# Performance work log

Hardware: AMD Instinct MI355X
Metric: run time of the kernel (lower is better)

Reference implementation:

```python
"""Two-layer interleaved hybrid streaming-encoder trunk (chunk-causal, CHUNK = 64).

Layer i uses token mixer (i mod 2): layer 0 = multi-scale retention (RetNet,
chunkwise-recurrent form), layer 1 = Mamba-2 SSD mixer (grouped B/C, causal
depthwise conv, SiLU gate, chunked scan). Every layer is followed by a dense
squared-ReLU MLP. Every sub-layer uses sandwich RMSNorm:
    h = h + RMSNorm_post(sublayer(RMSNorm_pre(h))).

Inputs : x (BATCH, SEQ, D_MODEL) float32 plus per-layer parameters (stacked on a
         leading layer axis per parameter family).
Output : (BATCH, SEQ, D_MODEL).
"""
import math
import jax, jax.numpy as jnp
from jax import lax

D_MODEL = 2048
BATCH = 2
SEQ = 8192
DEPTH = 2

CHUNK = 64
N_MIXERS = 2
N_RET_LAYERS = (DEPTH + 1) // 2
N_SSD_LAYERS = DEPTH // 2
RMS_EPS = 1e-6

RET_HEAD_DK = 256
RET_HEADS = D_MODEL // RET_HEAD_DK
RET_QK = RET_HEADS * RET_HEAD_DK
RET_HEAD_DV = 2 * RET_HEAD_DK
RET_V = RET_HEADS * RET_HEAD_DV
RET_IN = 2 * RET_QK + 2 * RET_V
ROPE_BASE = 10000.0
GN_EPS = 1e-5

SSD_EXPAND = 2
SSD_D_INNER = SSD_EXPAND * D_MODEL
SSD_HEADDIM = 64
SSD_HEADS = SSD_D_INNER // SSD_HEADDIM
SSD_GROUPS = 8
SSD_HEADS_PER_GROUP = SSD_HEADS // SSD_GROUPS
SSD_STATE = 128
SSD_CONV_W = 4
SSD_CONV_DIM = SSD_D_INNER + 2 * SSD_GROUPS * SSD_STATE
SSD_IN = SSD_D_INNER + SSD_CONV_DIM + SSD_HEADS
SSD_NORM_GROUPS = SSD_GROUPS

D_FF = 4 * D_MODEL


def rms_norm(x, w):
    xf = x.astype(jnp.float32)
    y = xf * lax.rsqrt(jnp.mean(xf * xf, axis=-1, keepdims=True) + RMS_EPS)
    return (y * w.astype(jnp.float32)).astype(x.dtype)


def to_chunks(t):
    b, s = t.shape[:2]
    return jnp.moveaxis(t.reshape(b, s // CHUNK, CHUNK, *t.shape[2:]), 1, 0)


def from_chunks(t):
    t = jnp.moveaxis(t, 0, 1)
    return t.reshape(t.shape[0], t.shape[1] * t.shape[2], *t.shape[3:])


def rotary(t, pos):
    half = t.shape[-1] // 2
    inv_freq = ROPE_BASE ** (-jnp.arange(half, dtype=jnp.float32) / half)
    ang = pos.astype(jnp.float32)[:, None] * inv_freq[None, :]
    cos = jnp.cos(ang)[None, :, None, :]
    sin = jnp.sin(ang)[None, :, None, :]
    t1, t2 = t[..., :half], t[..., half:]
    return jnp.concatenate([t1 * cos - t2 * sin, t1 * sin + t2 * cos], axis=-1)


def retention_mixer(u, w_in, gn_w, w_out):
    """Multi-scale retention, chunkwise-recurrent, chunk-causal.
    Within a chunk: decay gamma^|n-m| (whole chunk visible); across chunks the
    standard RetNet recurrence R_i = gamma^B R_{i-1} + K^T (V * zeta)."""
    b, s, _ = u.shape
    f32 = jnp.float32
    proj = u @ w_in
    q, k, v, g = jnp.split(proj, [RET_QK, 2 * RET_QK, 2 * RET_QK + RET_V], axis=-1)
    pos = jnp.arange(s)
    q = rotary(q.astype(f32).reshape(b, s, RET_HEADS, RET_HEAD_DK), pos)
    k = rotary(k.astype(f32).reshape(b, s, RET_HEADS, RET_HEAD_DK), pos) * (RET_HEAD_DK ** -0.5)
    v = v.astype(f32).reshape(b, s, RET_HEADS, RET_HEAD_DV)

    log_gamma = jnp.log1p(-jnp.exp2(-5.0 - jnp.arange(RET_HEADS, dtype=f32)))
    idx = jnp.arange(CHUNK, dtype=f32)
    dist = jnp.abs(idx[:, None] - idx[None, :])
    dmat = jnp.exp(dist[None] * log_gamma[:, None, None])
    xi = jnp.exp((idx[:, None] + 1.0) * log_gamma[None, :])
    zeta = jnp.exp((CHUNK - 1.0 - idx)[:, None] * log_gamma[None, :])
    chunk_decay = jnp.exp(CHUNK * log_gamma)

    def step(state, inp):
        qc, kc, vc = inp
        scores = jnp.einsum('blhd,bmhd->bhlm', qc, kc) * dmat[None]
        inner = jnp.einsum('bhlm,bmhv->blhv', scores, vc)
        cross = jnp.einsum('blhd,bhdv->blhv', qc, state) * xi[None, :, :, None]
        state = state * chunk_decay[None, :, None, None] + jnp.einsum(
            'bmhd,bmhv->bhdv', kc * zeta[None, :, :, None], vc)
        return state, inner + cross

    state0 = jnp.zeros((b, RET_HEADS, RET_HEAD_DK, RET_HEAD_DV), f32)
    _, o = lax.scan(step, state0, (to_chunks(q), to_chunks(k), to_chunks(v)))
    o = from_chunks(o)
    mu = jnp.mean(o, axis=-1, keepdims=True)
    var = jnp.mean(jnp.square(o - mu), axis=-1, keepdims=True)
    o = ((o - mu) * lax.rsqrt(var + GN_EPS)).reshape(b, s, RET_V) * gn_w.astype(f32)
    y = jax.nn.silu(g.astype(f32)) * o
    return y.astype(u.dtype) @ w_out


def causal_depthwise_conv(t, w, bias):
    s = t.shape[1]
    width = w.shape[0]
    tp = jnp.pad(t, ((0, 0), (width - 1, 0), (0, 0)))
    out = bias[None, None, :]
    for tap in range(width):
        out = out + tp[:, tap:tap + s, :] * w[tap][None, None, :]
    return out


def ssd_mixer(u, w_in, conv_w, conv_b, dt_bias, a_log, d_skip, norm_w, w_out):
    """Mamba-2 SSD mixer with grouped B/C, chunked scan over CHUNK-frame chunks."""
    b, s, _ = u.shape
    f32 = jnp.float32
    G, R, P, N = SSD_GROUPS, SSD_HEADS_PER_GROUP, SSD_HEADDIM, SSD_STATE
    proj = u @ w_in
    z, xbc, dt = jnp.split(proj, [SSD_D_INNER, SSD_D_INNER + SSD_CONV_DIM], axis=-1)
    xbc = jax.nn.silu(causal_depthwise_conv(xbc, conv_w, conv_b))
    xs, bm, cm = jnp.split(xbc, [SSD_D_INNER, SSD_D_INNER + G * N], axis=-1)
    xs = xs.astype(f32).reshape(b, s, G, R, P)
    bm = bm.astype(f32).reshape(b, s, G, N)
    cm = cm.astype(f32).reshape(b, s, G, N)
    dt = jax.nn.softplus(dt.astype(f32) + dt_bias.astype(f32)).reshape(b, s, G, R)
    a = -jnp.exp(a_log.astype(f32)).reshape(G, R)
    da = dt * a[None, None]
    xdt = xs * dt[..., None]
    tril = jnp.tril(jnp.ones((CHUNK, CHUNK), dtype=bool))

    def step(state, inp):
        xc, ac, bc, cc = inp
        acum = jnp.cumsum(ac, axis=1)
        seg = acum[:, :, None] - acum[:, None, :]
        lmat = jnp.exp(jnp.where(tril[None, :, :, None, None], seg, -jnp.inf))
        cb = jnp.einsum('blgn,bsgn->blsg', cc, bc)
        y_diag = jnp.einsum('blsgr,bsgrp->blgrp', cb[..., None] * lmat, xc)
        y_off = jnp.einsum('blgn,bgrpn->blgrp', cc, state) * jnp.exp(acum)[..., None]
        decay_to_end = jnp.exp(acum[:, -1:] - acum)
        state = state * jnp.exp(acum[:, -1])[..., None, None] + jnp.einsum(
            'bsgn,bsgrp->bgrpn', bc, xc * decay_to_end[..., None])
        return state, y_diag + y_off

    state0 = jnp.zeros((b, G, R, P, N), f32)
    _, ys = lax.scan(step, state0, (to_chunks(xdt), to_chunks(da), to_chunks(bm), to_chunks(cm)))
    y = from_chunks(ys) + d_skip.astype(f32).reshape(G, R)[None, None, :, :, None] * xs
    y = y.reshape(b, s, SSD_D_INNER) * jax.nn.silu(z.astype(f32))
    yg = y.reshape(b, s, SSD_NORM_GROUPS, SSD_D_INNER // SSD_NORM_GROUPS)
    yg = yg * lax.rsqrt(jnp.mean(yg * yg, axis=-1, keepdims=True) + RMS_EPS)
    y = yg.reshape(b, s, SSD_D_INNER) * norm_w.astype(f32)
    return y.astype(u.dtype) @ w_out


def sq_relu_mlp(u, w_up, w_down):
    h = jax.nn.relu(u @ w_up)
    return (h * h) @ w_down


def setup_inputs(seed: int = 0) -> dict:
    key = jax.random.key(seed)
    ks = jax.random.split(key, 20)
    f32 = jnp.float32

    def nrm(k, shape, scale):
        return jax.random.normal(k, shape, f32) * scale

    def gain(k, shape):
        return 1.0 + 0.05 * jax.random.normal(k, shape, f32)

    x = jax.random.normal(ks[0], (BATCH, SEQ, D_MODEL), f32)
    norm_mix_pre = gain(ks[1], (DEPTH, D_MODEL))
    norm_mix_post = gain(ks[2], (DEPTH, D_MODEL))
    norm_ffn_pre = gain(ks[3], (DEPTH, D_MODEL))
    norm_ffn_post = gain(ks[4], (DEPTH, D_MODEL))

    ret_w_in = nrm(ks[5], (N_RET_LAYERS, D_MODEL, RET_IN), D_MODEL ** -0.5)
    ret_gn_w = gain(ks[6], (N_RET_LAYERS, RET_V))
    ret_w_out = nrm(ks[7], (N_RET_LAYERS, RET_V, D_MODEL), RET_V ** -0.5)

    ssd_w_in = nrm(ks[8], (N_SSD_LAYERS, D_MODEL, SSD_IN), D_MODEL ** -0.5)
    ssd_conv_w = nrm(ks[9], (N_SSD_LAYERS, SSD_CONV_W, SSD_CONV_DIM), SSD_CONV_W ** -0.5)
    ssd_conv_b = nrm(ks[10], (N_SSD_LAYERS, SSD_CONV_DIM), 0.02)
    dt0 = jnp.exp(jax.random.uniform(ks[11], (N_SSD_LAYERS, SSD_HEADS), f32,
                                     math.log(1e-3), math.log(1e-1)))
    ssd_dt_bias = dt0 + jnp.log(-jnp.expm1(-dt0))
    ssd_a_log = jnp.log(jax.random.uniform(ks[12], (N_SSD_LAYERS, SSD_HEADS), f32, 1.0, 16.0))
    ssd_d = gain(ks[13], (N_SSD_LAYERS, SSD_HEADS))
    ssd_norm_w = gain(ks[14], (N_SSD_LAYERS, SSD_D_INNER))
    ssd_w_out = nrm(ks[15], (N_SSD_LAYERS, SSD_D_INNER, D_MODEL), SSD_D_INNER ** -0.5)

    mlp_w_up = nrm(ks[16], (DEPTH, D_MODEL, D_FF), D_MODEL ** -0.5)
    mlp_w_down = nrm(ks[17], (DEPTH, D_FF, D_MODEL), D_FF ** -0.5)

    return {"x": x,
            "norm_mix_pre": norm_mix_pre, "norm_mix_post": norm_mix_post,
            "norm_ffn_pre": norm_ffn_pre, "norm_ffn_post": norm_ffn_post,
            "ret_w_in": ret_w_in, "ret_gn_w": ret_gn_w, "ret_w_out": ret_w_out,
            "ssd_w_in": ssd_w_in, "ssd_conv_w": ssd_conv_w, "ssd_conv_b": ssd_conv_b,
            "ssd_dt_bias": ssd_dt_bias, "ssd_a_log": ssd_a_log, "ssd_d": ssd_d,
            "ssd_norm_w": ssd_norm_w, "ssd_w_out": ssd_w_out,
            "mlp_w_up": mlp_w_up, "mlp_w_down": mlp_w_down}


def reference(x, norm_mix_pre, norm_mix_post, norm_ffn_pre, norm_ffn_post,
              ret_w_in, ret_gn_w, ret_w_out,
              ssd_w_in, ssd_conv_w, ssd_conv_b, ssd_dt_bias, ssd_a_log, ssd_d,
              ssd_norm_w, ssd_w_out, mlp_w_up, mlp_w_down):
    h = x
    for i in range(DEPTH):
        j = i // N_MIXERS
        u = rms_norm(h, norm_mix_pre[i])
        if i % N_MIXERS == 0:
            m = retention_mixer(u, ret_w_in[j], ret_gn_w[j], ret_w_out[j])
        else:
            m = ssd_mixer(u, ssd_w_in[j], ssd_conv_w[j], ssd_conv_b[j], ssd_dt_bias[j],
                          ssd_a_log[j], ssd_d[j], ssd_norm_w[j], ssd_w_out[j])
        h = h + rms_norm(m, norm_mix_post[i])
        u = rms_norm(h, norm_ffn_pre[i])
        h = h + rms_norm(sq_relu_mlp(u, mlp_w_up[i], mlp_w_down[i]), norm_ffn_post[i])
    return h
```

## Files before the change

### kernel.hip

```cpp
#include <hip/hip_runtime.h>
#include <hip/hip_cooperative_groups.h>
#include <cstdio>
namespace cg = cooperative_groups;

#define LAS __attribute__((address_space(3)))
typedef unsigned short bf16_t;
typedef short bf16x8 __attribute__((ext_vector_type(8)));
typedef short s16x4 __attribute__((ext_vector_type(4)));
typedef float f32x4 __attribute__((ext_vector_type(4)));
typedef float f32x2 __attribute__((ext_vector_type(2)));
typedef unsigned u32x4 __attribute__((ext_vector_type(4)));
typedef unsigned u32x2 __attribute__((ext_vector_type(2)));

constexpr int T = 16384, DM = 2048, SEQ = 8192;
constexpr int RIN = 12288;
constexpr int SIN = 10304, SINP = 10496;
constexpr int DFF = 8192;
constexpr int NTHREADS = 512;
constexpr int LDS_STAGE = 131072;
constexpr int LDS_BYTES = LDS_STAGE + 16;

constexpr size_t OFF_WA = 0;
constexpr size_t OFF_WB = 50331648;
constexpr size_t OFF_ACT = OFF_WB + 33554432;
constexpr size_t ACT_BYTES = 402653184;
constexpr size_t HID_BYTES = 268435456;
constexpr size_t OFF_R2 = OFF_ACT + ACT_BYTES;
constexpr size_t R2_BYTES = 134217728;
constexpr size_t OFF_ROT = OFF_R2 + 67108864;
constexpr size_t OFF_HALO = OFF_R2 + 67108864;
constexpr size_t OFF_DTV = OFF_R2 + 67108864 + 16777216;
constexpr size_t OFF_ACV = OFF_DTV + 4194304;
constexpr size_t OFF_CBG = OFF_R2;
constexpr size_t OFF_BAR = OFF_R2 + 100663296;
constexpr size_t WS_END = OFF_R2 + R2_BYTES;

__device__ __forceinline__ unsigned f2bf(float f) { unsigned u = __float_as_uint(f); return (u + 0x7fffu + ((u >> 16) & 1u)) >> 16; }
__device__ __forceinline__ unsigned pk2(float lo, float hi) { return f2bf(lo) | (f2bf(hi) << 16); }
__device__ __forceinline__ float bflo(unsigned w) { return __uint_as_float(w << 16); }
__device__ __forceinline__ float bfhi(unsigned w) { return __uint_as_float(w & 0xffff0000u); }
__device__ __forceinline__ float bf2f(bf16_t b) { return __uint_as_float(((unsigned)b) << 16); }
__device__ __forceinline__ unsigned cvt_pk_bf16(float lo, float hi) { unsigned r; asm volatile("v_cvt_pk_bf16_f32 %0, %1, %2" : "=v"(r) : "v"(lo), "v"(hi)); return r; }
__device__ __forceinline__ float wave_sum(float v) {
#pragma unroll
    for (int o = 32; o >= 1; o >>= 1) v += __shfl_xor(v, o);
    return v;
}
__device__ __forceinline__ int otid() { int t = threadIdx.x; asm volatile("" : "+v"(t)); return t; }
#define LDS_BARRIER() do { asm volatile("s_waitcnt lgkmcnt(0)" ::: "memory"); __builtin_amdgcn_s_barrier(); asm volatile("" ::: "memory"); } while (0)
__device__ __forceinline__ float silu(float x) { return x / (1.0f + __expf(-x)); }

__device__ __forceinline__ bf16x8 tr_frag(LAS unsigned char* img, int rs, int kbase, int n0, int lane) {
    const int g = lane >> 4, q = (lane & 15) >> 2, p = lane & 3;
    LAS unsigned char* a0 = img + (kbase + 8 * g + q) * rs + (n0 + 4 * p) * 2;
    s16x4 a = __builtin_amdgcn_ds_read_tr16_b64_v4i16((LAS s16x4*)a0);
    s16x4 b = __builtin_amdgcn_ds_read_tr16_b64_v4i16((LAS s16x4*)(a0 + 4 * rs));
    bf16x8 r = {a[0], a[1], a[2], a[3], b[0], b[1], b[2], b[3]};
    return r;
}

namespace pg8 {
constexpr int BM = 256, BK = 64, HALF = 128, HTB = HALF * BK * 2, STAGE_BYTES = 8 * HTB, NXCD = 8, WGM = 8;
__device__ __forceinline__ int lds_byte(int r, int c) { const int st = (r >> 4) * 2 + (c >> 5), rr = r & 15, cc = c & 31, ob = rr * 64 + cc * 2; return st * 1024 + (ob ^ (((ob >> 9) & 1) << 5)); }
__device__ __forceinline__ void stage_rc(int b, int& R, int& C) { const int st = b / 1024, sb = b % 1024, swz = sb ^ (((sb >> 9) & 1) << 5); R = (st >> 1) * 16 + swz / 64; C = (st & 1) * 32 + (swz % 64) / 2; }
__device__ __forceinline__ int perm32(int rho) { const int n = rho >> 4, i = rho & 15; return 8 * (i >> 2) + 4 * n + (i & 3); }
struct Unit { int pm, pn; };
struct Gemm { const bf16_t* A; const bf16_t* Bt; int M, N, K, lda; int kind; void* out; int ldc; const float* rot; };
struct StaticOrder {
    int nM, nN, nwg, G, c;
    __device__ void init(int M, int N, int G_, int c_) { nM = M / BM; nN = N / BM; nwg = nM * nN; G = G_; c = c_; }
    __device__ bool next(int i, Unit& u) const {
        const long L = (long)i * G + c; if (L >= nwg) return false;
        int wgid = (int)L; { const int q = nwg / NXCD, r = nwg % NXCD, xcd = wgid % NXCD, off = wgid / NXCD; wgid = (xcd < r ? xcd * (q + 1) : r * (q + 1) + (xcd - r) * q) + off; }
        const int nig = WGM * nN, gid = wgid / nig, fm = gid * WGM, gsz = (nM - fm) < WGM ? (nM - fm) : WGM;
        u.pm = fm + ((wgid % nig) % gsz); u.pn = (wgid % nig) / gsz; return true;
// ... 151 lines not shown
    constexpr int RS = 144;
    const int nnt = c.Ndst / 128, ntile = (c.K / 64) * nnt;
    const int c4 = tid & 31, kq = tid >> 5;
    f32x4 r[4];
#define CW_LOAD(u_) do { const int nt_ = (u_) % nnt, kt_ = (u_) / nnt; const int col_ = nt_ * 128 + c4 * 4; \
        const float* sp_ = c.src + (size_t)(kt_ * 64 + kq * 4) * c.Nsrc + col_; const bool ok_ = col_ < c.Nsrc; \
        _Pragma("unroll") for (int i_ = 0; i_ < 4; ++i_) r[i_] = ok_ ? *(const f32x4*)(sp_ + (size_t)i_ * c.Nsrc) : (f32x4){0.f, 0.f, 0.f, 0.f}; } while (0)
    int u = wg;
    if (u < ntile) CW_LOAD(u);
    while (u < ntile) {
#pragma unroll
        for (int e = 0; e < 4; ++e) { u32x2 w; w.x = pk2(r[0][e], r[1][e]); w.y = pk2(r[2][e], r[3][e]); *(LAS u32x2*)(lds + (c4 * 4 + e) * RS + kq * 8) = w; }
        const int un = u + G;
        if (un < ntile) CW_LOAD(un);
        LDS_BARRIER();
        {
            const int nt = u % nnt, kt = u / nnt, n0 = nt * 128;
            const bool pm = c.permq && n0 < 4096;
#pragma unroll
            for (int i = 0; i < 2; ++i) { const int idx = i * 512 + tid, row = idx >> 3, kb = idx & 7;
                const u32x4 v = *(const LAS u32x4*)(lds + row * RS + kb * 16);
                const int drow = pm ? ((n0 & ~255) + 2 * row + ((n0 >> 7) & 1)) : (n0 + row);
                *(u32x4*)(c.dst + (size_t)drow * c.K + kt * 64 + kb * 8) = v; }
        }
        LDS_BARRIER();
        u = un;
    }
#undef CW_LOAD
}

struct NormDesc { int mode; const void* m; const void* hres; void* hout; const float* wpost; const float* wpre; bf16_t* ub; int hin_bf16, hout_bf16; };
__device__ __forceinline__ void norm_pass(const NormDesc& d, int wg, int G) {
    const int tid_ = otid(); const int wave = tid_ >> 6, lane = tid_ & 63;
    for (int row = wg * 8 + wave; row < T; row += G * 8) {
        const size_t ro = (size_t)row * DM;
        float v[4][8]; float ss = 0.f;
        if (d.mode == 0) {
#pragma unroll
            for (int i = 0; i < 4; ++i) { const int c = (i * 64 + lane) * 8; const f32x4 a = *(const f32x4*)((const float*)d.m + ro + c), b = *(const f32x4*)((const float*)d.m + ro + c + 4);
#pragma unroll
                for (int e = 0; e < 4; ++e) { v[i][e] = a[e]; v[i][4 + e] = b[e]; } }
        } else {
#pragma unroll
            for (int i = 0; i < 4; ++i) { const int c = (i * 64 + lane) * 8; const u32x4 a = *(const u32x4*)((const bf16_t*)d.m + ro + c);
                v[i][0] = bflo(a.x); v[i][1] = bfhi(a.x); v[i][2] = bflo(a.y); v[i][3] = bfhi(a.y); v[i][4] = bflo(a.z); v[i][5] = bfhi(a.z); v[i][6] = bflo(a.w); v[i][7] = bfhi(a.w); }
        }
#pragma unroll
        for (int i = 0; i < 4; ++i)
#pragma unroll
            for (int e = 0; e < 8; ++e) ss += v[i][e] * v[i][e];
        ss = wave_sum(ss);
        const float r = rsqrtf(ss * (1.0f / DM) + 1e-6f);
        float r2 = r;
        if (d.mode != 0) {
            float s2 = 0.f;
#pragma unroll
            for (int i = 0; i < 4; ++i) { const int c = (i * 64 + lane) * 8;
                const f32x4 w0 = *(const f32x4*)(d.wpost + c), w1 = *(const f32x4*)(d.wpost + c + 4);
                f32x4 h0, h1;
                if (d.hin_bf16) { const u32x4 hv = *(const u32x4*)((const bf16_t*)d.hres + ro + c); h0[0] = bflo(hv.x); h0[1] = bfhi(hv.x); h0[2] = bflo(hv.y); h0[3] = bfhi(hv.y); h1[0] = bflo(hv.z); h1[1] = bfhi(hv.z); h1[2] = bflo(hv.w); h1[3] = bfhi(hv.w); }
                else { h0 = *(const f32x4*)((const float*)d.hres + ro + c); h1 = *(const f32x4*)((const float*)d.hres + ro + c + 4); }
                f32x4 o0, o1;
#pragma unroll
                for (int e = 0; e < 4; ++e) { o0[e] = h0[e] + v[i][e] * r * w0[e]; o1[e] = h1[e] + v[i][4 + e] * r * w1[e]; v[i][e] = o0[e]; v[i][4 + e] = o1[e]; s2 += o0[e] * o0[e] + o1[e] * o1[e]; }
                if (d.hout_bf16) { u32x4 hw; hw.x = pk2(o0[0], o0[1]); hw.y = pk2(o0[2], o0[3]); hw.z = pk2(o1[0], o1[1]); hw.w = pk2(o1[2], o1[3]); *(u32x4*)((bf16_t*)d.hout + ro + c) = hw; }
                else { *(f32x4*)((float*)d.hout + ro + c) = o0; *(f32x4*)((float*)d.hout + ro + c + 4) = o1; } }
            if (d.mode == 1) { s2 = wave_sum(s2); r2 = rsqrtf(s2 * (1.0f / DM) + 1e-6f); }
        }
        if (d.mode != 2) {
#pragma unroll
            for (int i = 0; i < 4; ++i) { const int c = (i * 64 + lane) * 8;
                const f32x4 w0 = *(const f32x4*)(d.wpre + c), w1 = *(const f32x4*)(d.wpre + c + 4);
                u32x4 o; o.x = pk2(v[i][0] * r2 * w0[0], v[i][1] * r2 * w0[1]); o.y = pk2(v[i][2] * r2 * w0[2], v[i][3] * r2 * w0[3]);
                o.z = pk2(v[i][4] * r2 * w1[0], v[i][5] * r2 * w1[1]); o.w = pk2(v[i][6] * r2 * w1[2], v[i][7] * r2 * w1[3]);
                *(u32x4*)(d.ub + ro + c) = o; }
        }
    }
}

__device__ __forceinline__ void rot_table(float* rot, int wg, int G) {
    for (int e = wg * NTHREADS + otid(); e < SEQ * 128; e += G * NTHREADS) {
        const int pos = e >> 7, jf = e & 127;
        const float inv = exp2f(-(float)jf * (13.287712379549449f / 128.0f));
        const float ang = (float)pos * inv;
        const double a = (double)ang; const double k = rint(a * 0.15915494309189535); const float rf = (float)(a - k * 6.283185307179586);
        f32x2 cs; cs.x = cosf(rf); cs.y = sinf(rf);
        *(f32x2*)(rot + 2 * (size_t)e) = cs;
    }
}

__device__ __forceinline__ void ret_pre(const bf16_t* proj, bf16_t* Pg, LAS unsigned char* lds, int wg, int G) {
    const int tid = otid(), lane = tid & 63, wid = __builtin_amdgcn_readfirstlane(tid >> 6), fr = lane & 15, fq = lane >> 4;
    constexpr int QS = 528;
    LAS unsigned char* Qs = lds; LAS unsigned char* Ks = lds + 33792;
    const int lm = wid >> 1, c2 = wid & 1;
    u32x4 rq[4], rk[4];
    int u = wg;
    if (u < 2048) {
        const bf16_t* qb = proj + (size_t)((u >> 3) * 64) * RIN + (u & 7) * 256;
#pragma unroll
        for (int i = 0; i < 4; ++i) { const int idx = i * 512 + tid, row = idx >> 5, ch = idx & 31; rq[i] = *(const u32x4*)(qb + (size_t)row * RIN + ch * 8); rk[i] = *(const u32x4*)(qb + 2048 + (size_t)row * RIN + ch * 8); }
    }
    for (; u < 2048; u += G) {
        const int h = u & 7, t0 = (u >> 3) * 64;
#pragma unroll
        for (int i = 0; i < 4; ++i) { const int idx = i * 512 + tid, row = idx >> 5, ch = idx & 31; *(LAS u32x4*)(Qs + row * QS + ch * 16) = rq[i]; *(LAS u32x4*)(Ks + row * QS + ch * 16) = rk[i]; }
        LDS_BARRIER();
        const int un = u + G;
// ... 95 lines not shown
                for (int j = 0; j < 4; ++j) { const int l = lm * 16 + fq * 4 + j; ob[(size_t)l * RIN] = (bf16_t)f2bf(aI[j] + (aX0[j] + aX1[j]) * xi[j]); }
            }
#pragma unroll
            for (int a = 0; a < 2; ++a)
#pragma unroll
                for (int cc = 0; cc < 2; ++cc) accS[a][cc] *= cdecay;
#pragma unroll
            for (int ks = 0; ks < 2; ++ks) {
                const bf16x8 ad0 = tr_frag(Ks, QS, ks * 32, (wid * 2 + 0) * 16, lane);
                const bf16x8 ad1 = tr_frag(Ks, QS, ks * 32, (wid * 2 + 1) * 16, lane);
                const bf16x8 bv0 = tr_frag(Vz, VS, ks * 32, 0, lane);
                const bf16x8 bv1 = tr_frag(Vz, VS, ks * 32, 16, lane);
                accS[0][0] = __builtin_amdgcn_mfma_f32_16x16x32_bf16(ad0, bv0, accS[0][0], 0, 0, 0);
                accS[0][1] = __builtin_amdgcn_mfma_f32_16x16x32_bf16(ad0, bv1, accS[0][1], 0, 0, 0);
                accS[1][0] = __builtin_amdgcn_mfma_f32_16x16x32_bf16(ad1, bv0, accS[1][0], 0, 0, 0);
                accS[1][1] = __builtin_amdgcn_mfma_f32_16x16x32_bf16(ad1, bv1, accS[1][1], 0, 0, 0);
            }
#pragma unroll
            for (int a = 0; a < 2; ++a)
#pragma unroll
                for (int cc = 0; cc < 2; ++cc) {
                    u32x2 w; w.x = pk2(accS[a][cc][0], accS[a][cc][1]); w.y = pk2(accS[a][cc][2], accS[a][cc][3]);
                    *(LAS u32x2*)(Stn + (cc * 16 + fr) * QS + ((wid * 2 + a) * 16 + fq * 4) * 2) = w;
                }
            LDS_BARRIER();
          }
        }
#undef RET_LOAD
    }
}

__device__ __forceinline__ void ret_gn(bf16_t* proj, const float* gnw, int wg, int G) {
    const int tid_ = otid(); const int wave = tid_ >> 6, lane = tid_ & 63;
    for (int pair = wg * 8 + wave; pair < T * 8; pair += G * 8) {
        const int t = pair >> 3, h = pair & 7;
        bf16_t* op = proj + (size_t)t * RIN + 4096 + h * 512 + lane * 8;
        bf16_t* gp = op + 4096;
        const u32x4 ov = *(const u32x4*)op, gv = *(const u32x4*)gp;
        float o[8] = {bflo(ov.x), bfhi(ov.x), bflo(ov.y), bfhi(ov.y), bflo(ov.z), bfhi(ov.z), bflo(ov.w), bfhi(ov.w)};
        float g[8] = {bflo(gv.x), bfhi(gv.x), bflo(gv.y), bfhi(gv.y), bflo(gv.z), bfhi(gv.z), bflo(gv.w), bfhi(gv.w)};
        float s = 0.f;
#pragma unroll
        for (int e = 0; e < 8; ++e) s += o[e];
        const float mu = wave_sum(s) * (1.0f / 512.0f);
        float q = 0.f;
#pragma unroll
        for (int e = 0; e < 8; ++e) { o[e] -= mu; q += o[e] * o[e]; }
        const float rstd = rsqrtf(wave_sum(q) * (1.0f / 512.0f) + 1e-5f);
        const f32x4 w0 = *(const f32x4*)(gnw + h * 512 + lane * 8), w1 = *(const f32x4*)(gnw + h * 512 + lane * 8 + 4);
        float y[8];
#pragma unroll
        for (int e = 0; e < 8; ++e) y[e] = silu(g[e]) * (o[e] * rstd) * (e < 4 ? w0[e & 3] : w1[e & 3]);
        u32x4 w; w.x = pk2(y[0], y[1]); w.y = pk2(y[2], y[3]); w.z = pk2(y[4], y[5]); w.w = pk2(y[6], y[7]);
        *(u32x4*)gp = w;
    }
}

__device__ __forceinline__ void ssd_pre(const bf16_t* proj, bf16_t* halo, float* dtv, float* acv, const float* dt_bias, const float* a_log, int wg, int G) {
    const int tid = otid();
    const int gt = wg * NTHREADS + tid, gs = G * NTHREADS;
    for (int e = gt; e < 256 * 3 * 768; e += gs) {
        const int oc = e % 768, r = (e / 768) % 3, ck = e / (768 * 3);
        const u32x4 v = *(const u32x4*)(proj + (size_t)(ck * 64 + 61 + r) * SINP + 4096 + oc * 8);
        *(u32x4*)(halo + ((size_t)ck * 3 + r) * 6144 + oc * 8) = v;
    }
    const int wave = tid >> 6, lane = tid & 63;
    for (int task = wg * 8 + wave; task < 256 * 64; task += G * 8) {
        const int ck = task >> 6, hd = task & 63;
        const float x = bf2f(proj[(size_t)(ck * 64 + lane) * SINP + 10240 + hd]) + dt_bias[hd];
        const float dt = x > 20.f ? x : log1pf(expf(x));
        float sa = dt * (-expf(a_log[hd]));
#pragma unroll
        for (int o = 1; o < 64; o <<= 1) { const float tt = __shfl_up(sa, o); if (lane >= o) sa += tt; }
        dtv[(size_t)task * 64 + lane] = dt; acv[(size_t)task * 64 + lane] = sa;
    }
}
__device__ __forceinline__ void ssd_conv(bf16_t* proj, const bf16_t* halo, const float* cw, const float* cb, int wg, int G) {
    const int gt = wg * NTHREADS + otid(), gs = G * NTHREADS;
    for (int e = gt; e < 256 * 768; e += gs) {
        const int oc = e % 768, ck = e / 768, col = oc * 8;
        float w[4][8], bias[8];
#pragma unroll
        for (int tp = 0; tp < 4; ++tp) { const f32x4 a = *(const f32x4*)(cw + tp * 6144 + col), b = *(const f32x4*)(cw + tp * 6144 + col + 4);
#pragma unroll
            for (int i = 0; i < 4; ++i) { w[tp][i] = a[i]; w[tp][4 + i] = b[i]; } }
        { const f32x4 a = *(const f32x4*)(cb + col), b = *(const f32x4*)(cb + col + 4);
#pragma unroll
            for (int i = 0; i < 4; ++i) { bias[i] = a[i]; bias[4 + i] = b[i]; } }
        float p3[8], p2[8], p1[8];
        if ((ck & 127) == 0) {
#pragma unroll
            for (int i = 0; i < 8; ++i) { p3[i] = 0.f; p2[i] = 0.f; p1[i] = 0.f; }
        } else {
            const bf16_t* hp = halo + ((size_t)(ck - 1) * 3) * 6144 + col;
            const u32x4 a = *(const u32x4*)hp, b = *(const u32x4*)(hp + 6144), c = *(const u32x4*)(hp + 2 * 6144);
            p3[0] = bflo(a.x); p3[1] = bfhi(a.x); p3[2] = bflo(a.y); p3[3] = bfhi(a.y); p3[4] = bflo(a.z); p3[5] = bfhi(a.z); p3[6] = bflo(a.w); p3[7] = bfhi(a.w);
            p2[0] = bflo(b.x); p2[1] = bfhi(b.x); p2[2] = bflo(b.y); p2[3] = bfhi(b.y); p2[4] = bflo(b.z); p2[5] = bfhi(b.z); p2[6] = bflo(b.w); p2[7] = bfhi(b.w);
            p1[0] = bflo(c.x); p1[1] = bfhi(c.x); p1[2] = bflo(c.y); p1[3] = bfhi(c.y); p1[4] = bflo(c.z); p1[5] = bfhi(c.z); p1[6] = bflo(c.w); p1[7] = bfhi(c.w);
        }
        bf16_t* rp = proj + (size_t)(ck * 64) * SINP + 4096 + col;
        for (int r = 0; r < 64; ++r) {
            const u32x4 xv = *(const u32x4*)(rp + (size_t)r * SINP);
            float x[8] = {bflo(xv.x), bfhi(xv.x), bflo(xv.y), bfhi(xv.y), bflo(xv.z), bfhi(xv.z), bflo(xv.w), bfhi(xv.w)};
            float y[8];
#pragma unroll
            for (int i = 0; i < 8; ++i) { const float s = bias[i] + w[0][i] * p3[i] + w[1][i] * p2[i] + w[2][i] * p1[i] + w[3][i] * x[i]; y[i] = silu(s); p3[i] = p2[i]; p2[i] = p1[i]; p1[i] = x[i]; }
            u32x4 o; o.x = pk2(y[0], y[1]); o.y = pk2(y[2], y[3]); o.z = pk2(y[4], y[5]); o.w = pk2(y[6], y[7]);
            *(u32x4*)(rp + (size_t)r * SINP) = o;
        }
    }
}

__device__ __forceinline__ void ssd_cb(const bf16_t* proj, bf16_t* CBg, LAS unsigned char* lds, int wg, int G) {
    const int tid = otid(), lane = tid & 63, wid = __builtin_amdgcn_readfirstlane(tid >> 6), fr = lane & 15, fq = lane >> 4;
    constexpr int CS = 272;
    LAS unsigned char* Cs = lds; LAS unsigned char* Bs = lds + 17408;
    const int lm = wid >> 1, c2 = wid & 1;
    u32x4 rc[2], rb[2];
    int u = wg;
    if (u < 2048) {
        const bf16_t* bb = proj + (size_t)((u >> 3) * 64) * SINP + 8192 + (u & 7) * 128;
#pragma unroll
        for (int i = 0; i < 2; ++i) { const int idx = i * 512 + tid, row = idx >> 4, ch = idx & 15; rb[i] = *(const u32x4*)(bb + (size_t)row * SINP + ch * 8); rc[i] = *(const u32x4*)(bb + 1024 + (size_t)row * SINP + ch * 8); }
    }
    for (; u < 2048; u += G) {
        const int g = u & 7, t0 = (u >> 3) * 64;
#pragma unroll
        for (int i = 0; i < 2; ++i) { const int idx = i * 512 + tid, row = idx >> 4, ch = idx & 15; *(LAS u32x4*)(Cs + row * CS + ch * 16) = rc[i]; *(LAS u32x4*)(Bs + row * CS + ch * 16) = rb[i]; }
        LDS_BARRIER();
        const int un = u + G;
        if (un < 2048) {
            const bf16_t* bb = proj + (size_t)((un >> 3) * 64) * SINP + 8192 + (un & 7) * 128;
#pragma unroll
            for (int i = 0; i < 2; ++i) { const int idx = i * 512 + tid, row = idx >> 4, ch = idx & 15; rb[i] = *(const u32x4*)(bb + (size_t)row * SINP + ch * 8); rc[i] = *(const u32x4*)(bb + 1024 + (size_t)row * SINP + ch * 8); }
        }
        f32x4 aW0 = {0.f, 0.f, 0.f, 0.f}, aW1 = {0.f, 0.f, 0.f, 0.f};
#pragma unroll
        for (int ks = 0; ks < 4; ++ks) {
            const bf16x8 a = *(const LAS bf16x8*)(Cs + (lm * 16 + fr) * CS + ks * 64 + fq * 16);
            const bf16x8 b0 = *(const LAS bf16x8*)(Bs + ((c2 * 2 + 0) * 16 + fr) * CS + ks * 64 + fq * 16);
            const bf16x8 b1 = *(const LAS bf16x8*)(Bs + ((c2 * 2 + 1) * 16 + fr) * CS + ks * 64 + fq * 16);
// ... 89 lines not shown
            {
                const int pc = c2 * 16 + fr;
                bf16_t* ob = xb + (size_t)(c * 64) * SINP + pc;
#pragma unroll
                for (int j = 0; j < 4; ++j) { const int l = lm * 16 + fq * 4 + j;
                    const float xv = bf2f(*(const LAS bf16_t*)(Xs + l * XS + pc * 2)), zv = bf2f(*(const LAS bf16_t*)(Zs + l * XS + pc * 2));
                    const float y = aD[j] + (aY0[j] + aY1[j]) * expf(al[j]) + dsk * xv;
                    ob[(size_t)l * SINP] = (bf16_t)f2bf(y * silu(zv)); }
            }
            const float sdec = expf(atot);
            accT[0] *= sdec; accT[1] *= sdec;
#pragma unroll
            for (int ks = 0; ks < 2; ++ks) {
                const bf16x8 an_ = tr_frag(Bs, CS, ks * 32, wid * 16, lane);
                const bf16x8 bp0 = tr_frag(Xw, XS, ks * 32, 0, lane);
                const bf16x8 bp1 = tr_frag(Xw, XS, ks * 32, 16, lane);
                accT[0] = __builtin_amdgcn_mfma_f32_16x16x32_bf16(an_, bp0, accT[0], 0, 0, 0);
                accT[1] = __builtin_amdgcn_mfma_f32_16x16x32_bf16(an_, bp1, accT[1], 0, 0, 0);
            }
#pragma unroll
            for (int pi = 0; pi < 2; ++pi) {
                u32x2 w; w.x = pk2(accT[pi][0], accT[pi][1]); w.y = pk2(accT[pi][2], accT[pi][3]);
                *(LAS u32x2*)(Stn + (pi * 16 + fr) * CS + (wid * 16 + fq * 4) * 2) = w;
            }
            LDS_BARRIER();
          }
        }
#undef SSD_PREFETCH
    }
}

__device__ __forceinline__ void ssd_norm(bf16_t* proj, const float* nw, int wg, int G) {
    const int tid_ = otid(); const int wave = tid_ >> 6, lane = tid_ & 63;
    for (int pair = wg * 8 + wave; pair < T * 8; pair += G * 8) {
        const int t = pair >> 3, gr = pair & 7;
        bf16_t* yp = proj + (size_t)t * SINP + 4096 + gr * 512 + lane * 8;
        const u32x4 yv = *(const u32x4*)yp;
        float y[8] = {bflo(yv.x), bfhi(yv.x), bflo(yv.y), bfhi(yv.y), bflo(yv.z), bfhi(yv.z), bflo(yv.w), bfhi(yv.w)};
        float q = 0.f;
#pragma unroll
        for (int e = 0; e < 8; ++e) q += y[e] * y[e];
        const float r = rsqrtf(wave_sum(q) * (1.0f / 512.0f) + 1e-6f);
        const f32x4 w0 = *(const f32x4*)(nw + gr * 512 + lane * 8), w1 = *(const f32x4*)(nw + gr * 512 + lane * 8 + 4);
        u32x4 w; w.x = pk2(y[0] * r * w0[0], y[1] * r * w0[1]); w.y = pk2(y[2] * r * w0[2], y[3] * r * w0[3]);
        w.z = pk2(y[4] * r * w1[0], y[5] * r * w1[1]); w.w = pk2(y[6] * r * w1[2], y[7] * r * w1[3]);
        *(u32x4*)yp = w;
    }
}


#define XB_TMO      128
#define XB_XCNT(j)  (256  + 64 * (j))
#define XB_XSUB(j)  (1280 + 64 * (j))
#define XB_XGEN(j)  (2304 + 64 * (j))
#define XB_TOP      3328
#define XB_TOPGEN   3392
#define XCD_BAR_WORDS 3456
#define XB_SPIN_CAP (1u << 18)
__device__ __forceinline__ unsigned xb_ld(unsigned* p)              { return __hip_atomic_load(p, __ATOMIC_RELAXED, __HIP_MEMORY_SCOPE_AGENT); }
__device__ __forceinline__ unsigned xb_add(unsigned* p, unsigned v) { return __hip_atomic_fetch_add(p, v, __ATOMIC_RELAXED, __HIP_MEMORY_SCOPE_AGENT); }
__device__ __forceinline__ unsigned xb_xcc_id() { return (unsigned)__builtin_amdgcn_s_getreg((3 << 11) | 20) & 0xFu; }
#define XB_SPIN(cond, bar) do { unsigned _sp = 0; while (cond) { __builtin_amdgcn_s_sleep(1); \
    if ((++_sp & 255u) == 0u) { if (xb_ld(&(bar)[XB_TMO])) break; if (_sp > XB_SPIN_CAP) { atomicAdd(&(bar)[XB_TMO], 1u); break; } } } } while (0)
struct XcdBarrier { unsigned* bar; unsigned x; volatile LAS unsigned* st; };
__device__ __forceinline__ XcdBarrier xcd_barrier_post(unsigned* bar, volatile LAS unsigned* st) {
    XcdBarrier b; b.bar = bar; b.x = xb_xcc_id(); b.st = st;
    if (threadIdx.x == 0) (void)xb_add(&bar[XB_XCNT(b.x)], 1u);
    return b;
}
__device__ __forceinline__ void xcd_barrier_complete(unsigned* bar, unsigned x, unsigned& nloc, unsigned& nx) {
    const unsigned G = gridDim.x * gridDim.y * gridDim.z;
    unsigned sum, cnt, mine, sp = 0u;
    for (;;) {
        sum = 0u; cnt = 0u; mine = 0u;
#pragma unroll
        for (unsigned j = 0; j < 16; ++j) { const unsigned c = xb_ld(&bar[XB_XCNT(j)]); sum += c; cnt += (c > 0u) ? 1u : 0u; mine = (j == x) ? c : mine; }
        if (sum == G) break;
        __builtin_amdgcn_s_sleep(1);
        if ((++sp & 255u) == 0u) { if (xb_ld(&bar[XB_TMO])) break; if (sp > XB_SPIN_CAP) { atomicAdd(&bar[XB_TMO], 1u); break; } }
    }
    nloc = mine > 0u ? mine : 1u; nx = cnt > 0u ? cnt : 1u;
}
// ... 118 lines not shown
```

Measured before the change: 5.120 ms.

## Batch rows in norm passes and conv loop, use native bf16 convert

Replaces the software round-to-nearest bf16 conversion with compiler-native vector bf16 conversion (the hardware packed-convert instruction), and drops the volatile asm so the scheduler can reorder it. The RMSNorm, group-norm and SSD norm passes now process several rows per wave, issuing all global loads before the dependent reductions. The causal conv loop prefetches eight rows at a time. The aim is more memory-level parallelism and fewer ALU ops in these bandwidth-bound elementwise passes, at the cost of higher register pressure.

```diff
diff --git a/kernel.hip b/kernel.hip
--- a/kernel.hip
+++ b/kernel.hip
@@ -35,12 +35,13 @@
 constexpr size_t OFF_BAR = OFF_R2 + 100663296;
 constexpr size_t WS_END = OFF_R2 + R2_BYTES;
 
-__device__ __forceinline__ unsigned f2bf(float f) { unsigned u = __float_as_uint(f); return (u + 0x7fffu + ((u >> 16) & 1u)) >> 16; }
-__device__ __forceinline__ unsigned pk2(float lo, float hi) { return f2bf(lo) | (f2bf(hi) << 16); }
+typedef __bf16 bf16x2v __attribute__((ext_vector_type(2)));
+__device__ __forceinline__ unsigned cvt_pk_bf16(float lo, float hi) { const f32x2 v = {lo, hi}; const bf16x2v b = __builtin_convertvector(v, bf16x2v); return __builtin_bit_cast(unsigned, b); }
+__device__ __forceinline__ unsigned pk2(float lo, float hi) { return cvt_pk_bf16(lo, hi); }
+__device__ __forceinline__ unsigned f2bf(float f) { return (unsigned)__builtin_bit_cast(unsigned short, (__bf16)f); }
 __device__ __forceinline__ float bflo(unsigned w) { return __uint_as_float(w << 16); }
 __device__ __forceinline__ float bfhi(unsigned w) { return __uint_as_float(w & 0xffff0000u); }
 __device__ __forceinline__ float bf2f(bf16_t b) { return __uint_as_float(((unsigned)b) << 16); }
-__device__ __forceinline__ unsigned cvt_pk_bf16(float lo, float hi) { unsigned r; asm volatile("v_cvt_pk_bf16_f32 %0, %1, %2" : "=v"(r) : "v"(lo), "v"(hi)); return r; }
 __device__ __forceinline__ float wave_sum(float v) {
 #pragma unroll
     for (int o = 32; o >= 1; o >>= 1) v += __shfl_xor(v, o);
@@ -258,48 +259,69 @@
 struct NormDesc { int mode; const void* m; const void* hres; void* hout; const float* wpost; const float* wpre; bf16_t* ub; int hin_bf16, hout_bf16; };
 __device__ __forceinline__ void norm_pass(const NormDesc& d, int wg, int G) {
     const int tid_ = otid(); const int wave = tid_ >> 6, lane = tid_ & 63;
-    for (int row = wg * 8 + wave; row < T; row += G * 8) {
-        const size_t ro = (size_t)row * DM;
-        float v[4][8]; float ss = 0.f;
-        if (d.mode == 0) {
-#pragma unroll
-            for (int i = 0; i < 4; ++i) { const int c = (i * 64 + lane) * 8; const f32x4 a = *(const f32x4*)((const float*)d.m + ro + c), b = *(const f32x4*)((const float*)d.m + ro + c + 4);
-#pragma unroll
-                for (int e = 0; e < 4; ++e) { v[i][e] = a[e]; v[i][4 + e] = b[e]; } }
-        } else {
-#pragma unroll
-            for (int i = 0; i < 4; ++i) { const int c = (i * 64 + lane) * 8; const u32x4 a = *(const u32x4*)((const bf16_t*)d.m + ro + c);
-                v[i][0] = bflo(a.x); v[i][1] = bfhi(a.x); v[i][2] = bflo(a.y); v[i][3] = bfhi(a.y); v[i][4] = bflo(a.z); v[i][5] = bfhi(a.z); v[i][6] = bflo(a.w); v[i][7] = bfhi(a.w); }
-        }
-#pragma unroll
-        for (int i = 0; i < 4; ++i)
-#pragma unroll
-            for (int e = 0; e < 8; ++e) ss += v[i][e] * v[i][e];
-        ss = wave_sum(ss);
-        const float r = rsqrtf(ss * (1.0f / DM) + 1e-6f);
-        float r2 = r;
+    constexpr int NR = 2;
+    for (int row0 = (wg * 8 + wave) * NR; row0 < T; row0 += G * 8 * NR) {
+        float v[NR][4][8]; float ss[NR], r[NR], r2[NR];
+#pragma unroll
+        for (int q = 0; q < NR; ++q) {
+            const size_t ro = (size_t)(row0 + q) * DM;
+            if (d.mode == 0) {
+#pragma unroll
+                for (int i = 0; i < 4; ++i) { const int c = (i * 64 + lane) * 8; const f32x4 a = *(const f32x4*)((const float*)d.m + ro + c), b = *(const f32x4*)((const float*)d.m + ro + c + 4);
+#pragma unroll
+                    for (int e = 0; e < 4; ++e) { v[q][i][e] = a[e]; v[q][i][4 + e] = b[e]; } }
+            } else {
+#pragma unroll
+                for (int i = 0; i < 4; ++i) { const int c = (i * 64 + lane) * 8; const u32x4 a = *(const u32x4*)((const bf16_t*)d.m + ro + c);
+                    v[q][i][0] = bflo(a.x); v[q][i][1] = bfhi(a.x); v[q][i][2] = bflo(a.y); v[q][i][3] = bfhi(a.y); v[q][i][4] = bflo(a.z); v[q][i][5] = bfhi(a.z); v[q][i][6] = bflo(a.w); v[q][i][7] = bfhi(a.w); }
+            }
+        }
+#pragma unroll
+        for (int q = 0; q < NR; ++q) {
+            float s = 0.f;
+#pragma unroll
+            for (int i = 0; i < 4; ++i)
+#pragma unroll
+                for (int e = 0; e < 8; ++e) s += v[q][i][e] * v[q][i][e];
+            ss[q] = s;
+        }
+#pragma unroll
+        for (int q = 0; q < NR; ++q) { ss[q] = wave_sum(ss[q]); r[q] = rsqrtf(ss[q] * (1.0f / DM) + 1e-6f); r2[q] = r[q]; }
         if (d.mode != 0) {
-            float s2 = 0.f;
-#pragma unroll
-            for (int i = 0; i < 4; ++i) { const int c = (i * 64 + lane) * 8;
-                const f32x4 w0 = *(const f32x4*)(d.wpost + c), w1 = *(const f32x4*)(d.wpost + c + 4);
-                f32x4 h0, h1;
-                if (d.hin_bf16) { const u32x4 hv = *(const u32x4*)((const bf16_t*)d.hres + ro + c); h0[0] = bflo(hv.x); h0[1] = bfhi(hv.x); h0[2] = bflo(hv.y); h0[3] = bfhi(hv.y); h1[0] = bflo(hv.z); h1[1] = bfhi(hv.z); h1[2] = bflo(hv.w); h1[3] = bfhi(hv.w); }
-                else { h0 = *(const f32x4*)((const float*)d.hres + ro + c); h1 = *(const f32x4*)((const float*)d.hres + ro + c + 4); }
-                f32x4 o0, o1;
-#pragma unroll
-                for (int e = 0; e < 4; ++e) { o0[e] = h0[e] + v[i][e] * r * w0[e]; o1[e] = h1[e] + v[i][4 + e] * r * w1[e]; v[i][e] = o0[e]; v[i][4 + e] = o1[e]; s2 += o0[e] * o0[e] + o1[e] * o1[e]; }
-                if (d.hout_bf16) { u32x4 hw; hw.x = pk2(o0[0], o0[1]); hw.y = pk2(o0[2], o0[3]); hw.z = pk2(o1[0], o1[1]); hw.w = pk2(o1[2], o1[3]); *(u32x4*)((bf16_t*)d.hout + ro + c) = hw; }
-                else { *(f32x4*)((float*)d.hout + ro + c) = o0; *(f32x4*)((float*)d.hout + ro + c + 4) = o1; } }
-            if (d.mode == 1) { s2 = wave_sum(s2); r2 = rsqrtf(s2 * (1.0f / DM) + 1e-6f); }
+            float s2[NR];
+#pragma unroll
+            for (int q = 0; q < NR; ++q) {
+                const size_t ro = (size_t)(row0 + q) * DM;
+                float s = 0.f;
+#pragma unroll
+                for (int i = 0; i < 4; ++i) { const int c = (i * 64 + lane) * 8;
+                    const f32x4 w0 = *(const f32x4*)(d.wpost + c), w1 = *(const f32x4*)(d.wpost + c + 4);
+                    f32x4 h0, h1;
+                    if (d.hin_bf16) { const u32x4 hv = *(const u32x4*)((const bf16_t*)d.hres + ro + c); h0[0] = bflo(hv.x); h0[1] = bfhi(hv.x); h0[2] = bflo(hv.y); h0[3] = bfhi(hv.y); h1[0] = bflo(hv.z); h1[1] = bfhi(hv.z); h1[2] = bflo(hv.w); h1[3] = bfhi(hv.w); }
+                    else { h0 = *(const f32x4*)((const float*)d.hres + ro + c); h1 = *(const f32x4*)((const float*)d.hres + ro + c + 4); }
+                    f32x4 o0, o1;
+#pragma unroll
+                    for (int e = 0; e < 4; ++e) { o0[e] = h0[e] + v[q][i][e] * r[q] * w0[e]; o1[e] = h1[e] + v[q][i][4 + e] * r[q] * w1[e]; v[q][i][e] = o0[e]; v[q][i][4 + e] = o1[e]; s += o0[e] * o0[e] + o1[e] * o1[e]; }
+                    if (d.hout_bf16) { u32x4 hw; hw.x = pk2(o0[0], o0[1]); hw.y = pk2(o0[2], o0[3]); hw.z = pk2(o1[0], o1[1]); hw.w = pk2(o1[2], o1[3]); *(u32x4*)((bf16_t*)d.hout + ro + c) = hw; }
+                    else { *(f32x4*)((float*)d.hout + ro + c) = o0; *(f32x4*)((float*)d.hout + ro + c + 4) = o1; } }
+                s2[q] = s;
+            }
+            if (d.mode == 1) {
+#pragma unroll
+                for (int q = 0; q < NR; ++q) { s2[q] = wave_sum(s2[q]); r2[q] = rsqrtf(s2[q] * (1.0f / DM) + 1e-6f); }
+            }
         }
         if (d.mode != 2) {
 #pragma unroll
-            for (int i = 0; i < 4; ++i) { const int c = (i * 64 + lane) * 8;
-                const f32x4 w0 = *(const f32x4*)(d.wpre + c), w1 = *(const f32x4*)(d.wpre + c + 4);
-                u32x4 o; o.x = pk2(v[i][0] * r2 * w0[0], v[i][1] * r2 * w0[1]); o.y = pk2(v[i][2] * r2 * w0[2], v[i][3] * r2 * w0[3]);
-                o.z = pk2(v[i][4] * r2 * w1[0], v[i][5] * r2 * w1[1]); o.w = pk2(v[i][6] * r2 * w1[2], v[i][7] * r2 * w1[3]);
-                *(u32x4*)(d.ub + ro + c) = o; }
+            for (int q = 0; q < NR; ++q) {
+                const size_t ro = (size_t)(row0 + q) * DM;
+#pragma unroll
+                for (int i = 0; i < 4; ++i) { const int c = (i * 64 + lane) * 8;
+                    const f32x4 w0 = *(const f32x4*)(d.wpre + c), w1 = *(const f32x4*)(d.wpre + c + 4);
+                    u32x4 o; o.x = pk2(v[q][i][0] * r2[q] * w0[0], v[q][i][1] * r2[q] * w0[1]); o.y = pk2(v[q][i][2] * r2[q] * w0[2], v[q][i][3] * r2[q] * w0[3]);
+                    o.z = pk2(v[q][i][4] * r2[q] * w1[0], v[q][i][5] * r2[q] * w1[1]); o.w = pk2(v[q][i][6] * r2[q] * w1[2], v[q][i][7] * r2[q] * w1[3]);
+                    *(u32x4*)(d.ub + ro + c) = o; }
+            }
         }
     }
 }
@@ -461,27 +483,31 @@
 
 __device__ __forceinline__ void ret_gn(bf16_t* proj, const float* gnw, int wg, int G) {
     const int tid_ = otid(); const int wave = tid_ >> 6, lane = tid_ & 63;
-    for (int pair = wg * 8 + wave; pair < T * 8; pair += G * 8) {
-        const int t = pair >> 3, h = pair & 7;
-        bf16_t* op = proj + (size_t)t * RIN + 4096 + h * 512 + lane * 8;
-        bf16_t* gp = op + 4096;
-        const u32x4 ov = *(const u32x4*)op, gv = *(const u32x4*)gp;
-        float o[8] = {bflo(ov.x), bfhi(ov.x), bflo(ov.y), bfhi(ov.y), bflo(ov.z), bfhi(ov.z), bflo(ov.w), bfhi(ov.w)};
-        float g[8] = {bflo(gv.x), bfhi(gv.x), bflo(gv.y), bfhi(gv.y), bflo(gv.z), bfhi(gv.z), bflo(gv.w), bfhi(gv.w)};
-        float s = 0.f;
-#pragma unroll
-        for (int e = 0; e < 8; ++e) s += o[e];
-        const float mu = wave_sum(s) * (1.0f / 512.0f);
-        float q = 0.f;
-#pragma unroll
-        for (int e = 0; e < 8; ++e) { o[e] -= mu; q += o[e] * o[e]; }
-        const float rstd = rsqrtf(wave_sum(q) * (1.0f / 512.0f) + 1e-5f);
-        const f32x4 w0 = *(const f32x4*)(gnw + h * 512 + lane * 8), w1 = *(const f32x4*)(gnw + h * 512 + lane * 8 + 4);
-        float y[8];
-#pragma unroll
-        for (int e = 0; e < 8; ++e) y[e] = silu(g[e]) * (o[e] * rstd) * (e < 4 ? w0[e & 3] : w1[e & 3]);
-        u32x4 w; w.x = pk2(y[0], y[1]); w.y = pk2(y[2], y[3]); w.z = pk2(y[4], y[5]); w.w = pk2(y[6], y[7]);
-        *(u32x4*)gp = w;
+    constexpr int NP = 4;
+    for (int pair0 = (wg * 8 + wave) * NP; pair0 < T * 8; pair0 += G * 8 * NP) {
+        u32x4 ov[NP], gv[NP];
+#pragma unroll
+        for (int q = 0; q < NP; ++q) { const int pair = pair0 + q, t = pair >> 3, h = pair & 7;
+            const bf16_t* op = proj + (size_t)t * RIN + 4096 + h * 512 + lane * 8; ov[q] = *(const u32x4*)op; gv[q] = *(const u32x4*)(op + 4096); }
+#pragma unroll
+        for (int q = 0; q < NP; ++q) { const int pair = pair0 + q, t = pair >> 3, h = pair & 7;
+            bf16_t* gp = proj + (size_t)t * RIN + 8192 + h * 512 + lane * 8;
+            float o[8] = {bflo(ov[q].x), bfhi(ov[q].x), bflo(ov[q].y), bfhi(ov[q].y), bflo(ov[q].z), bfhi(ov[q].z), bflo(ov[q].w), bfhi(ov[q].w)};
+            float g[8] = {bflo(gv[q].x), bfhi(gv[q].x), bflo(gv[q].y), bfhi(gv[q].y), bflo(gv[q].z), bfhi(gv[q].z), bflo(gv[q].w), bfhi(gv[q].w)};
+            float s = 0.f;
+#pragma unroll
+            for (int e = 0; e < 8; ++e) s += o[e];
+            const float mu = wave_sum(s) * (1.0f / 512.0f);
+            float qq = 0.f;
+#pragma unroll
+            for (int e = 0; e < 8; ++e) { o[e] -= mu; qq += o[e] * o[e]; }
+            const float rstd = rsqrtf(wave_sum(qq) * (1.0f / 512.0f) + 1e-5f);
+            const f32x4 w0 = *(const f32x4*)(gnw + h * 512 + lane * 8), w1 = *(const f32x4*)(gnw + h * 512 + lane * 8 + 4);
+            float y[8];
+#pragma unroll
+            for (int e = 0; e < 8; ++e) y[e] = silu(g[e]) * (o[e] * rstd) * (e < 4 ? w0[e & 3] : w1[e & 3]);
+            u32x4 w; w.x = pk2(y[0], y[1]); w.y = pk2(y[2], y[3]); w.z = pk2(y[4], y[5]); w.w = pk2(y[6], y[7]);
+            *(u32x4*)gp = w; }
     }
 }
 
@@ -528,14 +554,20 @@
             p1[0] = bflo(c.x); p1[1] = bfhi(c.x); p1[2] = bflo(c.y); p1[3] = bfhi(c.y); p1[4] = bflo(c.z); p1[5] = bfhi(c.z); p1[6] = bflo(c.w); p1[7] = bfhi(c.w);
         }
         bf16_t* rp = proj + (size_t)(ck * 64) * SINP + 4096 + col;
-        for (int r = 0; r < 64; ++r) {
-            const u32x4 xv = *(const u32x4*)(rp + (size_t)r * SINP);
+        for (int r8 = 0; r8 < 64; r8 += 8) {
+          u32x4 xvv[8];
+#pragma unroll
+          for (int rr = 0; rr < 8; ++rr) xvv[rr] = *(const u32x4*)(rp + (size_t)(r8 + rr) * SINP);
+#pragma unroll
+          for (int rr = 0; rr < 8; ++rr) {
+            const int r = r8 + rr; const u32x4 xv = xvv[rr];
             float x[8] = {bflo(xv.x), bfhi(xv.x), bflo(xv.y), bfhi(xv.y), bflo(xv.z), bfhi(xv.z), bflo(xv.w), bfhi(xv.w)};
             float y[8];
 #pragma unroll
             for (int i = 0; i < 8; ++i) { const float s = bias[i] + w[0][i] * p3[i] + w[1][i] * p2[i] + w[2][i] * p1[i] + w[3][i] * x[i]; y[i] = silu(s); p3[i] = p2[i]; p2[i] = p1[i]; p1[i] = x[i]; }
             u32x4 o; o.x = pk2(y[0], y[1]); o.y = pk2(y[2], y[3]); o.z = pk2(y[4], y[5]); o.w = pk2(y[6], y[7]);
             *(u32x4*)(rp + (size_t)r * SINP) = o;
+          }
         }
     }
 }
@@ -691,22 +723,25 @@
 
 __device__ __forceinline__ void ssd_norm(bf16_t* proj, const float* nw, int wg, int G) {
     const int tid_ = otid(); const int wave = tid_ >> 6, lane = tid_ & 63;
-    for (int pair = wg * 8 + wave; pair < T * 8; pair += G * 8) {
-        const int t = pair >> 3, gr = pair & 7;
-        bf16_t* yp = proj + (size_t)t * SINP + 4096 + gr * 512 + lane * 8;
-        const u32x4 yv = *(const u32x4*)yp;
-        float y[8] = {bflo(yv.x), bfhi(yv.x), bflo(yv.y), bfhi(yv.y), bflo(yv.z), bfhi(yv.z), bflo(yv.w), bfhi(yv.w)};
-        float q = 0.f;
-#pragma unroll
-        for (int e = 0; e < 8; ++e) q += y[e] * y[e];
-        const float r = rsqrtf(wave_sum(q) * (1.0f / 512.0f) + 1e-6f);
-        const f32x4 w0 = *(const f32x4*)(nw + gr * 512 + lane * 8), w1 = *(const f32x4*)(nw + gr * 512 + lane * 8 + 4);
-        u32x4 w; w.x = pk2(y[0] * r * w0[0], y[1] * r * w0[1]); w.y = pk2(y[2] * r * w0[2], y[3] * r * w0[3]);
-        w.z = pk2(y[4] * r * w1[0], y[5] * r * w1[1]); w.w = pk2(y[6] * r * w1[2], y[7] * r * w1[3]);
-        *(u32x4*)yp = w;
-    }
-}
-
+    constexpr int NP = 4;
+    for (int pair0 = (wg * 8 + wave) * NP; pair0 < T * 8; pair0 += G * 8 * NP) {
+        u32x4 yv[NP];
+#pragma unroll
+        for (int q = 0; q < NP; ++q) { const int pair = pair0 + q, t = pair >> 3, gr = pair & 7; yv[q] = *(const u32x4*)(proj + (size_t)t * SINP + 4096 + gr * 512 + lane * 8); }
+#pragma unroll
+        for (int q = 0; q < NP; ++q) { const int pair = pair0 + q, t = pair >> 3, gr = pair & 7;
+            bf16_t* yp = proj + (size_t)t * SINP + 4096 + gr * 512 + lane * 8;
+            float y[8] = {bflo(yv[q].x), bfhi(yv[q].x), bflo(yv[q].y), bfhi(yv[q].y), bflo(yv[q].z), bfhi(yv[q].z), bflo(yv[q].w), bfhi(yv[q].w)};
+            float qq = 0.f;
+#pragma unroll
+            for (int e = 0; e < 8; ++e) qq += y[e] * y[e];
+            const float r = rsqrtf(wave_sum(qq) * (1.0f / 512.0f) + 1e-6f);
+            const f32x4 w0 = *(const f32x4*)(nw + gr * 512 + lane * 8), w1 = *(const f32x4*)(nw + gr * 512 + lane * 8 + 4);
+            u32x4 w; w.x = pk2(y[0] * r * w0[0], y[1] * r * w0[1]); w.y = pk2(y[2] * r * w0[2], y[3] * r * w0[3]);
+            w.z = pk2(y[4] * r * w1[0], y[5] * r * w1[1]); w.w = pk2(y[6] * r * w1[2], y[7] * r * w1[3]);
+            *(u32x4*)yp = w; }
+    }
+}
 
 #define XB_TMO      128
 #define XB_XCNT(j)  (256  + 64 * (j))
```

Measured after the change: 5.048 ms. No clear change (-1.4%).
